# Kernel tuning notes

Measured on AMD Instinct MI355X. Metric: run time of the kernel, lower is better.

The kernel has to match this reference:

```python
"""Two-layer interleaved bidirectional hybrid encoder trunk applied to two request groups with shared weights.

Layer i uses token mixer (i mod 2): 0 -> differential attention with ALiBi (bidirectional |t-s| penalty),
1 -> grouped FNet Fourier mixing. Each mixer branch is widened Mamba-style: the single combined input
projection also emits a SiLU gate path of the branch width that multiplies the branch output before the
single output projection. Pre-RMSNorm, plain residual adds, one final RMSNorm.

Inputs : x_prompt (BATCH, SEQ, D_MODEL), x_sample (DEC_BATCH, DEC_SEQ, D_MODEL), weights.
Outputs: (y_prompt (BATCH, SEQ, D_MODEL), y_sample (DEC_BATCH, DEC_SEQ, D_MODEL)).
"""
import math
import jax, jax.numpy as jnp
from jax import lax

D_MODEL = 1024
BATCH = 1
SEQ = 16384
DEPTH = 2
DEC_BATCH = 8
DEC_SEQ = 2048

N_MIXERS = 2
N_ATTN_LAYERS = (DEPTH + 1) // 2
N_FNET_LAYERS = DEPTH // 2
DA_HEADS = 8
DA_HEAD_DIM = D_MODEL // DA_HEADS // 2
DA_V_DIM = 2 * DA_HEAD_DIM
FN_GROUPS = 8
FN_GROUP_DIM = D_MODEL // FN_GROUPS
Q_BLOCK = 128
EPS = 1e-6
SUBLN_EPS = 1e-5
LAMBDA_STD = 0.1


def lambda_init_fn(layer_idx):
    return 0.8 - 0.6 * math.exp(-0.3 * layer_idx)


def rmsnorm(x, g, eps=EPS):
    xf = x.astype(jnp.float32)
    xf = xf * lax.rsqrt(jnp.mean(xf * xf, axis=-1, keepdims=True) + eps)
    return (xf * g.astype(jnp.float32)).astype(x.dtype)


def alibi_slopes(n_heads):
    return 2.0 ** (-(8.0 / n_heads) * jnp.arange(1, n_heads + 1, dtype=jnp.float32))


def diff_attn_branch(h, w_in, w_out, lq1, lk1, lq2, lk2, subln_g, lam_init):
    B, S, D = h.shape
    H, d = DA_HEADS, DA_HEAD_DIM
    proj = h @ w_in
    q, k, v, z = jnp.split(proj, 4, axis=-1)
    q = q.reshape(B, S, H, 2, d).transpose(0, 2, 3, 1, 4)
    k = k.reshape(B, S, H, 2, d).transpose(0, 2, 3, 1, 4)
    v = v.reshape(B, S, H, DA_V_DIM).transpose(0, 2, 1, 3)
    f32 = jnp.float32
    lam = (jnp.exp(jnp.sum(lq1.astype(f32) * lk1.astype(f32)))
           - jnp.exp(jnp.sum(lq2.astype(f32) * lk2.astype(f32))) + lam_init)
    slopes = alibi_slopes(H)
    kpos = jnp.arange(S, dtype=f32)
    scale = d ** -0.5

    def block(start):
        qb = lax.dynamic_slice_in_dim(q, start, Q_BLOCK, axis=3)
        s = jnp.einsum('bhmqd,bhmkd->bhmqk', qb, k,
                       preferred_element_type=f32) * scale
        qpos = start.astype(f32) + jnp.arange(Q_BLOCK, dtype=f32)
        dist = jnp.abs(qpos[:, None] - kpos[None, :])
        s = s - (slopes[:, None, None] * dist)[None, :, None]
        p = jax.nn.softmax(s, axis=-1)
        pd = p[:, :, 0] - lam * p[:, :, 1]
        return jnp.einsum('bhqk,bhkv->bhqv', pd.astype(v.dtype), v)

    starts = jnp.arange(S // Q_BLOCK, dtype=jnp.int32) * Q_BLOCK
    o = lax.map(block, starts)
    o = o.transpose(1, 0, 3, 2, 4).reshape(B, S, H, DA_V_DIM)
    o = rmsnorm(o, subln_g, SUBLN_EPS) * (1.0 - lam_init)
    o = o.reshape(B, S, D) * jax.nn.silu(z)
    return o @ w_out


def fourier_branch(h, w_in, w_out):
    B, S, D = h.shape
    u, z = jnp.split(h @ w_in, 2, axis=-1)
    ug = u.astype(jnp.float32).reshape(B, S, FN_GROUPS, FN_GROUP_DIM)
    f = jnp.fft.fft2(ug, axes=(1, 3), norm="ortho").real
    f = f.reshape(B, S, D).astype(h.dtype)
    return (f * jax.nn.silu(z)) @ w_out


def trunk(x, attn_norm, attn_w_in, attn_lambda_q1, attn_lambda_k1, attn_lambda_q2,
          attn_lambda_k2, attn_subln, attn_w_out, fnet_norm, fnet_w_in, fnet_w_out, final_norm):
    for i in range(DEPTH):
        j = i // N_MIXERS
        if i % N_MIXERS == 0:
            h = rmsnorm(x, attn_norm[j])
            x = x + diff_attn_branch(h, attn_w_in[j], attn_w_out[j], attn_lambda_q1[j],
                                     attn_lambda_k1[j], attn_lambda_q2[j], attn_lambda_k2[j],
                                     attn_subln[j], lambda_init_fn(i))
        else:
            h = rmsnorm(x, fnet_norm[j])
            x = x + fourier_branch(h, fnet_w_in[j], fnet_w_out[j])
    return rmsnorm(x, final_norm)


def setup_inputs(seed: int = 0) -> dict:
    key = jax.random.key(seed)
    ks = jax.random.split(key, 16)
    D = D_MODEL
    na, nf = N_ATTN_LAYERS, N_FNET_LAYERS
    nrm = jax.random.normal
    return {
        "x_prompt": nrm(ks[0], (BATCH, SEQ, D), jnp.float32),
        "x_sample": nrm(ks[1], (DEC_BATCH, DEC_SEQ, D), jnp.float32),
        "attn_norm": 1.0 + 0.01 * nrm(ks[2], (na, D), jnp.float32),
        "attn_w_in": nrm(ks[3], (na, D, 4 * D), jnp.float32) * D ** -0.5,
        "attn_lambda_q1": LAMBDA_STD * nrm(ks[4], (na, DA_HEAD_DIM), jnp.float32),
        "attn_lambda_k1": LAMBDA_STD * nrm(ks[5], (na, DA_HEAD_DIM), jnp.float32),
        "attn_lambda_q2": LAMBDA_STD * nrm(ks[6], (na, DA_HEAD_DIM), jnp.float32),
        "attn_lambda_k2": LAMBDA_STD * nrm(ks[7], (na, DA_HEAD_DIM), jnp.float32),
        "attn_subln": 1.0 + 0.01 * nrm(ks[8], (na, DA_V_DIM), jnp.float32),
        "attn_w_out": nrm(ks[9], (na, D, D), jnp.float32) * D ** -0.5,
        "fnet_norm": 1.0 + 0.01 * nrm(ks[10], (nf, D), jnp.float32),
        "fnet_w_in": nrm(ks[11], (nf, D, 2 * D), jnp.float32) * D ** -0.5,
        "fnet_w_out": nrm(ks[12], (nf, D, D), jnp.float32) * D ** -0.5,
        "final_norm": 1.0 + 0.01 * nrm(ks[13], (D,), jnp.float32),
    }


def reference(x_prompt, x_sample, attn_norm, attn_w_in, attn_lambda_q1, attn_lambda_k1,
              attn_lambda_q2, attn_lambda_k2, attn_subln, attn_w_out, fnet_norm, fnet_w_in,
              fnet_w_out, final_norm):
    y_prompt = trunk(x_prompt, attn_norm, attn_w_in, attn_lambda_q1, attn_lambda_k1,
                     attn_lambda_q2, attn_lambda_k2, attn_subln, attn_w_out, fnet_norm,
                     fnet_w_in, fnet_w_out, final_norm)
    y_sample = trunk(x_sample, attn_norm, attn_w_in, attn_lambda_q1, attn_lambda_k1,
                     attn_lambda_q2, attn_lambda_k2, attn_subln, attn_w_out, fnet_norm,
                     fnet_w_in, fnet_w_out, final_norm)
    return (y_prompt, y_sample)
```

## Files before the change

kernel.hip:

```cpp
#include <hip/hip_runtime.h>
#include <hip/hip_cooperative_groups.h>
#include <cstdio>
#include <cstdint>
namespace cg = cooperative_groups;
namespace pg8 {
#define PG8_LAS __attribute__((address_space(3)))
typedef unsigned short bf16_t;
typedef short bf16x8 __attribute__((ext_vector_type(8)));
typedef float f32x4 __attribute__((ext_vector_type(4)));
typedef unsigned u32x4 __attribute__((ext_vector_type(4)));
constexpr int BM = 256, BK = 64, HALF = 128, HTB = HALF * BK * 2  , STAGE_BYTES = 8 * HTB, NXCD = 8, WGM = 8;

__host__ __device__ __forceinline__ int lds_byte(int r, int c) { const int st = (r >> 4) * 2 + (c >> 5), rr = r & 15, cc = c & 31, ob = rr * 64 + cc * 2; return st * 1024 + (ob ^ (((ob >> 9) & 1) << 5)); }
__host__ __device__ __forceinline__ void stage_rc(int b, int& R, int& C) { const int st = b / 1024, sb = b % 1024, swz = sb ^ (((sb >> 9) & 1) << 5); R = (st >> 1) * 16 + swz / 64; C = (st & 1) * 32 + (swz % 64) / 2; }
__host__ __device__ __forceinline__ int perm32(int rho) { const int n = rho >> 4, i = rho & 15; return 8 * (i >> 2) + 4 * n + (i & 3); }

struct Unit { int pm, pn; };
struct Gemm { const bf16_t* A; const bf16_t* Bt; int M, N, K, lda, ldb; };

struct StaticOrder {
    int nM, nN, nwg, G, c;
    __host__ __device__ void init(int M, int N, int G_, int c_) { nM = M / BM; nN = N / BM; nwg = nM * nN; G = G_; c = c_; }
    __host__ __device__ bool next(int i, Unit& u) const {
        const long L = (long)i * G + c; if (L >= nwg) return false;
// ... 232 lines not shown
struct Params {
    const float* xp; const float* xs; const float* attn_norm; const float* w_in0; const float* lq1; const float* lk1; const float* lq2; const float* lk2;
    const float* subln; const float* w_out0; const float* fnet_norm; const float* w_in1; const float* w_out1; const float* final_norm;
    float* out; unsigned char* ws;
};

__device__ __forceinline__ unsigned pk2(float lo, float hi) { f32x2_t v = {lo, hi}; bf16x2_t b = __builtin_convertvector(v, bf16x2_t); return __builtin_bit_cast(unsigned, b); }
__device__ __forceinline__ float bf_lo(unsigned u) { return __uint_as_float(u << 16); }
__device__ __forceinline__ float bf_hi(unsigned u) { return __uint_as_float(u & 0xffff0000u); }
__device__ __forceinline__ float wave_sum(float v) { v += __shfl_xor(v, 32); v += __shfl_xor(v, 16); v += __shfl_xor(v, 8); v += __shfl_xor(v, 4); v += __shfl_xor(v, 2); v += __shfl_xor(v, 1); return v; }
__device__ __forceinline__ float silu_f(float z) { return z / (1.0f + __expf(-z)); }
__device__ __forceinline__ int crow(int r, int hi) { return (r & 3) + 8 * (r >> 2) + 4 * hi; }
#define BLK_SYNC() __syncthreads()

struct EpiRowBf16 {
    static constexpr bool PERM = true, AFTER_DRAIN = false;
    bf16_t* b0; bf16_t* b1; bf16_t* b2; bf16_t* b3; int ld0, ld1; int split_cols; const float* rstat; int stat_is_sumsq; float scale0; unsigned* nrm;
    __device__ __forceinline__ void operator()(const pg8::f32x4 (&acc)[2][2][4][2], const pg8::Unit& u, int wr, int wc, int fr, int fq) const {
        const int row0 = u.pm * 256 + wr * 64 + fr; int colt = u.pn * 256; const int t = colt / split_cols; colt -= t * split_cols;
        bf16_t* b = (t == 0) ? b0 : (t == 1) ? b1 : (t == 2) ? b2 : b3; const int ld = (t == 0) ? ld0 : ld1; const float sc = (t == 0) ? scale0 : 1.0f;
        const int col0 = colt + wc * 32 + 8 * fq; const bool donrm = (nrm != nullptr) && (t < 2); float mx[2] = {0.f, 0.f};
#pragma unroll
        for (int ai = 0; ai < 2; ++ai)
#pragma unroll
            for (int m = 0; m < 4; ++m) {
                const int row = row0 + ai * 128 + m * 16; float rs = rstat[row];
                if (stat_is_sumsq) rs = rsqrtf(rs * (1.0f / 1024.0f) + EPS);
                rs *= sc; bf16_t* rowp = b + (size_t)row * ld + col0;
#pragma unroll
                for (int bj = 0; bj < 2; ++bj) { const pg8::f32x4 v0 = acc[ai][bj][m][0] * rs, v1 = acc[ai][bj][m][1] * rs;
                    u32x4 w; w.x = pk2(v0[0], v0[1]); w.y = pk2(v0[2], v0[3]); w.z = pk2(v1[0], v1[1]); w.w = pk2(v1[2], v1[3]);
                    *(u32x4*)(rowp + bj * 128) = w;
                    if (donrm) { float ps = (v0[0] * v0[0] + v0[1] * v0[1]) + (v0[2] * v0[2] + v0[3] * v0[3]) + (v1[0] * v1[0] + v1[1] * v1[1]) + (v1[2] * v1[2] + v1[3] * v1[3]);
                        ps += __shfl_xor(ps, 16); ps += __shfl_xor(ps, 32); mx[bj] = fmaxf(mx[bj], ps); } }
            }
        if (donrm) {
#pragma unroll
            for (int bj = 0; bj < 2; ++bj) { float v = mx[bj]; v = fmaxf(v, __shfl_xor(v, 1)); v = fmaxf(v, __shfl_xor(v, 2)); v = fmaxf(v, __shfl_xor(v, 4)); v = fmaxf(v, __shfl_xor(v, 8));
                if ((threadIdx.x & 63) == 0) atomicMax(nrm + t * 32 + ((colt + bj * 128 + wc * 32) >> 6) * 2 + (wc & 1), __float_as_uint(v)); }
        }
    }
};
struct EpiFold {
    static constexpr bool PERM = true, AFTER_DRAIN = false;
    bf16_t* O; int g;
    __device__ __forceinline__ void operator()(const pg8::f32x4 (&acc)[2][2][4][2], const pg8::Unit& u, int wr, int wc, int fr, int fq) const {
        const int col0 = u.pn * 256 + wc * 32 + 8 * fq;
#pragma unroll
        for (int ai = 0; ai < 2; ++ai)
#pragma unroll
            for (int m = 0; m < 4; ++m) {
                const int j = wr * 64 + m * 16 + fr; bf16_t* rowp = O + (size_t)(ai * 1024 + g * 128 + j) * 1024 + col0;
#pragma unroll
                for (int bj = 0; bj < 2; ++bj) { const pg8::f32x4 v0 = acc[ai][bj][m][0], v1 = acc[ai][bj][m][1];
                    u32x4 w; w.x = pk2(v0[0], v0[1]); w.y = pk2(v0[2], v0[3]); w.z = pk2(v1[0], v1[1]); w.w = pk2(v1[2], v1[3]);
                    *(u32x4*)(rowp + bj * 128) = w; }
            }
    }
};
struct EpiResid {
    static constexpr bool PERM = false, AFTER_DRAIN = false;
    const float* resA; const float* resB; float* out; bf16_t* outb; float* ss;
    __device__ __forceinline__ void operator()(const pg8::f32x4 (&acc)[2][2][4][2], const pg8::Unit& u, int wr, int wc, int fr, int fq) const {
        const int row0 = u.pm * 256 + wr * 64 + fr; const int col0 = u.pn * 256 + wc * 32 + 4 * fq;
#pragma unroll
        for (int ai = 0; ai < 2; ++ai)
#pragma unroll
            for (int m = 0; m < 4; ++m) {
                const int row = row0 + ai * 128 + m * 16;
                const float* rp = (row < SEQP) ? (resA + (size_t)row * DM) : (resB + (size_t)(row - SEQP) * DM);
                float s = 0.f;
#pragma unroll
                for (int bj = 0; bj < 2; ++bj)
#pragma unroll
                    for (int n = 0; n < 2; ++n) { const int col = col0 + bj * 128 + n * 16;
                        const pg8::f32x4 r = *(const pg8::f32x4*)(rp + col); const pg8::f32x4 v = r + acc[ai][bj][m][n];
                        *(pg8::f32x4*)(out + (size_t)row * DM + col) = v;
                        if (outb) { u32x2 w; w.x = pk2(v[0], v[1]); w.y = pk2(v[2], v[3]); *(u32x2*)(outb + (size_t)row * DM + col) = w; }
                        s += (v[0] * v[0] + v[1] * v[1]) + (v[2] * v[2] + v[3] * v[3]); }
                s += __shfl_xor(s, 16); s += __shfl_xor(s, 32);
                if (fq == 0) atomicAdd(ss + row, s);
            }
    }
};
struct OneUnit { int pn; __device__ bool next(int i, pg8::Unit& u) const { if (i > 0) return false; u.pm = 0; u.pn = pn; return true; }
    __device__ __forceinline__ void a_ready(const pg8::Unit&) const {} __device__ __forceinline__ void done(const pg8::Unit&) const {} };

__device__ __forceinline__ void transpose_item(const float* W, int ldw, const float* gain, bf16_t* WT, LAS float* scr, int item, int nblk, int lane) {
    const int kb = item / nblk, nb = item % nblk, k0 = 64 * kb, n0 = 32 * nb;
#pragma unroll 8
    for (int i = 0; i < 32; ++i) { const int kk = 2 * i + (lane >> 5); const float gk = gain ? gain[k0 + kk] : 1.0f; scr[kk * 33 + (lane & 31)] = W[(size_t)(k0 + kk) * ldw + n0 + (lane & 31)] * gk; }
    asm volatile("s_waitcnt lgkmcnt(0)" ::: "memory");
    const int c = lane & 7;
#pragma unroll
    for (int j = 0; j < 4; ++j) { const int n = (lane >> 3) + 8 * j; const LAS float* s = scr + (8 * c) * 33 + n;
        u32x4 o; o.x = pk2(s[0 * 33], s[1 * 33]); o.y = pk2(s[2 * 33], s[3 * 33]); o.z = pk2(s[4 * 33], s[5 * 33]); o.w = pk2(s[6 * 33], s[7 * 33]);
        *(u32x4*)(WT + (size_t)(n0 + n) * 1024 + k0 + 8 * c) = o; }
    asm volatile("s_waitcnt lgkmcnt(0)" ::: "memory");
}

__device__ __forceinline__ void phase0(const Params& p, LAS unsigned char* lds, bf16_t* XB) {
    const int tid = threadIdx.x, lane = tid & 63, wave = tid >> 6;
    const int gw = blockIdx.x * 8 + wave, NGW = gridDim.x * 8;
    for (int row = gw; row < MTOT; row += NGW) {
        const float* xr = (row < SEQP) ? (p.xp + (size_t)row * DM) : (p.xs + (size_t)(row - SEQP) * DM);
        f32x4 v[4]; float ss = 0.f;
#pragma unroll
        for (int i = 0; i < 4; ++i) { v[i] = *(const f32x4*)(xr + 4 * (lane + 64 * i)); ss += (v[i][0] * v[i][0] + v[i][1] * v[i][1]) + (v[i][2] * v[i][2] + v[i][3] * v[i][3]); }
        ss = wave_sum(ss);
        if (lane == 0) g_r0[row] = rsqrtf(ss * (1.0f / 1024.0f) + EPS);
#pragma unroll
        for (int i = 0; i < 4; ++i) { u32x2 w; w.x = pk2(v[i][0], v[i][1]); w.y = pk2(v[i][2], v[i][3]); *(u32x2*)(XB + (size_t)row * DM + 4 * (lane + 64 * i)) = w; }
    }
    for (int i = blockIdx.x * NTHR + tid; i < MTOT; i += gridDim.x * NTHR) { g_ss1[i] = 0.f; g_ss2[i] = 0.f; }
    if (blockIdx.x == 0 && tid < 64) { g_nrm[tid] = 0u; if (tid < 4) g_ctr[tid] = 0u; }
    if (blockIdx.x == 0) for (int i = tid; i < XCD_BAR_WORDS; i += NTHR) g_bar[i] = 0u;
    LAS float* scr = (LAS float*)(lds + wave * 8704);
    constexpr int I0 = 16 * 128, I1 = 16 * 32, NIT = I0 + 3 * I1;
    for (int it = gw; it < NIT; it += NGW) {
        int r = it;
        if (r < I0) { transpose_item(p.w_in0, 4096, p.attn_norm, g_w0t, scr, r, 128, lane); continue; } r -= I0;
        if (r < I1) { transpose_item(p.w_out0, 1024, nullptr, g_wo0t, scr, r, 32, lane); continue; } r -= I1;
        if (r < I1) { transpose_item(p.w_in1 + 1024, 2048, p.fnet_norm, g_w1t + (size_t)2048 * 1024, scr, r, 32, lane); continue; } r -= I1;
        transpose_item(p.w_out1, 1024, nullptr, g_wo1t, scr, r, 32, lane);
    }
    for (int i = blockIdx.x * NTHR + tid; i < 1024 * 256; i += gridDim.x * NTHR) {
        const int k = i >> 8, c4 = (i & 255) * 4; const f32x4 w = *(const f32x4*)(p.w_in1 + (size_t)k * 2048 + c4); const float gk = p.fnet_norm[k];
        u32x2 o; o.x = pk2(w[0] * gk, w[1] * gk); o.y = pk2(w[2] * gk, w[3] * gk); *(u32x2*)(g_ws1 + (size_t)k * 1024 + c4) = o;
    }
    for (int i = blockIdx.x * NTHR + tid; i < 256 * 128; i += gridDim.x * NTHR) {
        const int rr = i >> 7, n = i & 127, k = rr & 127, part = rr >> 7; const float th = (float)((k * n) & 127) * (6.283185307179586f / 128.0f);
        const float v = part ? sinf(th) : cosf(th); g_tab128[i] = (bf16_t)(pk2(v, 0.f) & 0xffffu);
    }
    for (int i = blockIdx.x * NTHR + tid; i < 32 * 32; i += gridDim.x * NTHR) {
        const int kk = i >> 5, j = i & 31, k1 = kk & 15, po = kk >> 4, n1 = j & 15, pi = j >> 4; const float th = (float)((k1 * n1) & 15) * (6.283185307179586f / 16.0f);
        float v; if (po == 0) v = pi ? -sinf(th) : cosf(th); else v = pi ? -cosf(th) : -sinf(th);
        g_tab16[i] = (bf16_t)(pk2(v, 0.f) & 0xffffu);
    }
}

constexpr int AT_KP = 144, AT_VP = 320, AT_K2 = 64 * AT_KP, AT_V = 2 * 64 * AT_KP, AT_STAGE = AT_V + 64 * AT_VP, AT_XP = 528;
typedef short v4i16_t __attribute__((ext_vector_type(4)));
__device__ __forceinline__ s16x4 tr_read(LAS const unsigned char* p) { return __builtin_bit_cast(s16x4, __builtin_amdgcn_ds_read_tr16_b64_v4i16((LAS v4i16_t*)p)); }
__device__ __forceinline__ bf16x8 cat8(s16x4 a, s16x4 b) { return (bf16x8){a[0], a[1], a[2], a[3], b[0], b[1], b[2], b[3]}; }
__device__ __forceinline__ bf16x8 neg8(bf16x8 a) { typedef int i32x4 __attribute__((ext_vector_type(4))); i32x4 v = __builtin_bit_cast(i32x4, a); v = v ^ (int)0x80008000; return __builtin_bit_cast(bf16x8, v); }
#define MFMA32(a, b, c) __builtin_amdgcn_mfma_f32_32x32x16_bf16((a), (b), (c), 0, 0, 0)

__device__ __forceinline__ void attn_phase(const Params& p, LAS unsigned char* lds, const bf16_t* Qb, const bf16_t* Kb, const bf16_t* Vb, const bf16_t* Zb, bf16_t* Ob, unsigned* ctr) {
    const int tid = threadIdx.x, lane = tid & 63, wave = __builtin_amdgcn_readfirstlane(tid >> 6), r32 = lane & 31, hi = lane >> 5;
    const int map = wave >> 2, qs = wave & 3;
    float lam;
    { const float a = wave_sum(p.lq1[lane] * p.lk1[lane]), b = wave_sum(p.lq2[lane] * p.lk2[lane]); lam = expf(a) - expf(b) + 0.2f; }
    const int g16 = lane >> 4, i16 = lane & 15, tq = i16 >> 2, tp = i16 & 3;
    LAS unsigned* qword = (LAS unsigned*)(lds + 2 * AT_STAGE);
    for (;;) {
        if (tid == 0) *qword = atomicAdd(ctr, 1u);
        BLK_SYNC();
        const int unit = (int)*qword;
        if (unit >= 2048) break;
        int R0s, S, h, q0;
        if (unit < 1024) { R0s = 0; S = SEQP; h = 7 - (unit >> 7); q0 = (unit & 127) * 128; }
        else { const int v = unit - 1024; h = 7 - (v >> 7); R0s = SEQP + ((v >> 4) & 7) * SEQS; S = SEQS; q0 = (v & 15) * 128; }
        const float slope2 = exp2f(-(float)(h + 1)) * LOG2E;
        const int qrow = R0s + q0 + qs * 32 + r32;
        bf16x8 qf[4];
        { const bf16_t* qp = Qb + (size_t)qrow * DM + h * 128 + map * 64 + hi * 8; const bf16_t* kp = Kb + (size_t)qrow * DM + h * 128 + map * 64 + hi * 8;
          float qq = 0.f, qk = 0.f;
#pragma unroll
          for (int st = 0; st < 4; ++st) { qf[st] = *(const bf16x8*)(qp + st * 16); const bf16x8 ks = *(const bf16x8*)(kp + st * 16);
#pragma unroll
              for (int e = 0; e < 8; ++e) { const float qv = __uint_as_float(((unsigned)(unsigned short)qf[st][e]) << 16), kv = __uint_as_float(((unsigned)(unsigned short)ks[e]) << 16); qq = __builtin_fmaf(qv, qv, qq); qk = __builtin_fmaf(qv, kv, qk); } }
          qq += __shfl_xor(qq, 32); qk += __shfl_xor(qk, 32);
#pragma unroll
          for (int sh = 1; sh < 32; sh <<= 1) { qq = fmaxf(qq, __shfl_xor(qq, sh)); qk = fminf(qk, __shfl_xor(qk, sh)); }
          LAS float* wst = (LAS float*)(lds + 2 * AT_STAGE + 64);
          if (lane == 0) { wst[wave * 2] = qq; wst[wave * 2 + 1] = qk; }
        }
        BLK_SYNC();
        int t_lo, t_hi;
        { LAS const float* wst = (LAS const float*)(lds + 2 * AT_STAGE + 64);
          float thr = -1.0e30f;
#pragma unroll
          for (int mm = 0; mm < 2; ++mm) { const int e = (2 * h + mm) * 2;
              const float kn2 = __uint_as_float(g_nrm[32 + e]) + __uint_as_float(g_nrm[32 + e + 1]);
              float qmx = 0.f, smn = 1.0e30f;
#pragma unroll
              for (int w = 0; w < 4; ++w) { qmx = fmaxf(qmx, wst[(mm * 4 + w) * 2]); smn = fminf(smn, wst[(mm * 4 + w) * 2 + 1]); }
              thr = fmaxf(thr, sqrtf(qmx * kn2) * 1.02f - smn + 0.05f); }
          thr += 25.0f - log2f(1.0f - exp2f(-slope2));
          const float dminf = fminf(fmaxf(ceilf(thr / slope2), 1.0f), 1.0e6f); const int dmin = (int)dminf;
          const int NTL = S / 64; int lo = q0 - dmin + 1; lo = lo < 0 ? 0 : lo; int hiK = q0 + 127 + dmin - 1; hiK = hiK > S - 1 ? S - 1 : hiK;
          t_lo = lo >> 6; t_hi = hiK >> 6; if (t_hi > NTL - 1) t_hi = NTL - 1; }
        const float nslope2 = -slope2;
        const float qposf = (float)(q0 + qs * 32 + r32 - 4 * hi);
        float l = 0.f;
        f32x16 o[4];
#pragma unroll
        for (int db = 0; db < 4; ++db)
#pragma unroll
            for (int r = 0; r < 16; ++r) o[db][r] = 0.f;
        const bf16_t* gsrc[4]; int ldst[4];
#pragma unroll
        for (int i = 0; i < 4; ++i) { const int c = tid + 512 * i;
            if (i < 2) { const int row = c >> 4, ch = c & 15; gsrc[i] = Kb + (size_t)(R0s + t_lo * 64 + row) * DM + h * 128 + ch * 8; ldst[i] = (ch >> 3) * AT_K2 + row * AT_KP + (ch & 7) * 16; }
            else { const int c2 = c - 1024, row = c2 >> 4, ch = c2 & 15; gsrc[i] = Vb + (size_t)(R0s + t_lo * 64 + row) * DM + h * 128 + ch * 8; ldst[i] = AT_V + row * AT_VP + ch * 16; } }
        u32x4 stg[2][4];
#pragma unroll
        for (int i = 0; i < 4; ++i) stg[0][i] = *(const u32x4*)(gsrc[i]);
        const int ntl = t_hi - t_lo + 1;
        if (ntl > 1) {
#pragma unroll
            for (int i = 0; i < 4; ++i) stg[1][i] = *(const u32x4*)(gsrc[i] + (size_t)64 * DM);
        }
#pragma unroll
        for (int i = 0; i < 4; ++i) *(LAS u32x4*)(lds + ldst[i]) = stg[0][i];
        __builtin_amdgcn_s_waitcnt(0x0F70);
        BLK_SYNC();
        for (int tt2 = 0; tt2 < ntl; tt2 += 2) {
#pragma unroll
          for (int par = 0; par < 2; ++par) {
            const int tt = tt2 + par;
            if (tt < ntl) {
            const int stage = par;
            if (tt + 2 < ntl) {
#pragma unroll
                for (int i = 0; i < 4; ++i) stg[par][i] = *(const u32x4*)(gsrc[i] + (size_t)(tt + 2) * 64 * DM);
            }
            LAS const unsigned char* Kt = lds + stage * AT_STAGE + map * AT_K2 + r32 * AT_KP + hi * 16;
            LAS const unsigned char* vbase = lds + stage * AT_STAGE + AT_V + (4 * hi + tq) * AT_VP + (16 * (g16 & 1) + 4 * tp) * 2;
            bf16x8 kf0[4], kf1[4];
#pragma unroll
            for (int st = 0; st < 4; ++st) { kf0[st] = *(LAS const bf16x8*)(Kt + st * 32); kf1[st] = *(LAS const bf16x8*)(Kt + 32 * AT_KP + st * 32); }
            __builtin_amdgcn_sched_barrier(0);
            f32x16 s0, s1;
#pragma unroll
            for (int r = 0; r < 16; ++r) { s0[r] = 0.f; s1[r] = 0.f; }
#pragma unroll
            for (int st = 0; st < 4; ++st) { s0 = MFMA32(kf0[st], qf[st], s0); s1 = MFMA32(kf1[st], qf[st], s1); }
            bf16x8 vf[2][4];
#pragma unroll
            for (int ks = 0; ks < 4; ++ks) { LAS const unsigned char* a = vbase + (16 * ks) * AT_VP; vf[0][ks] = cat8(tr_read(a), tr_read(a + 8 * AT_VP)); }
            __builtin_amdgcn_sched_barrier(0);
            const float d0 = qposf - (float)((t_lo + tt) * 64);
            float rs = 0.f;
#pragma unroll
            for (int r = 0; r < 16; ++r) { const float c = (float)((r & 3) + 8 * (r >> 2));
                s0[r] = __builtin_amdgcn_exp2f(__builtin_fmaf(nslope2, fabsf(d0 - c), s0[r]));
                s1[r] = __builtin_amdgcn_exp2f(__builtin_fmaf(nslope2, fabsf(d0 - (32.0f + c)), s1[r]));
                rs += s0[r] + s1[r]; }
            l += rs;
            bf16x8 pf[4];
#pragma unroll
            for (int s = 0; s < 2; ++s) {
                u32x4 w0, w1;
                w0.x = pk2(s0[8 * s + 0], s0[8 * s + 1]); w0.y = pk2(s0[8 * s + 2], s0[8 * s + 3]); w0.z = pk2(s0[8 * s + 4], s0[8 * s + 5]); w0.w = pk2(s0[8 * s + 6], s0[8 * s + 7]);
                w1.x = pk2(s1[8 * s + 0], s1[8 * s + 1]); w1.y = pk2(s1[8 * s + 2], s1[8 * s + 3]); w1.z = pk2(s1[8 * s + 4], s1[8 * s + 5]); w1.w = pk2(s1[8 * s + 6], s1[8 * s + 7]);
                pf[s] = __builtin_bit_cast(bf16x8, w0); pf[2 + s] = __builtin_bit_cast(bf16x8, w1);
            }
            __builtin_amdgcn_sched_barrier(0);
#pragma unroll
            for (int db = 0; db < 4; ++db) {
                if (db < 3) {
#pragma unroll
                    for (int ks = 0; ks < 4; ++ks) { LAS const unsigned char* a = vbase + (16 * ks) * AT_VP + (db + 1) * 64; vf[(db + 1) & 1][ks] = cat8(tr_read(a), tr_read(a + 8 * AT_VP)); }
                }
#pragma unroll
                for (int ks = 0; ks < 4; ++ks) o[db] = MFMA32(vf[db & 1][ks], pf[ks], o[db]);
                __builtin_amdgcn_sched_barrier(0);
            }
            if (tt + 1 < ntl) {
#pragma unroll
                for (int i = 0; i < 4; ++i) *(LAS u32x4*)(lds + (stage ^ 1) * AT_STAGE + ldst[i]) = stg[par ^ 1][i];
            }
            BLK_SYNC();
            }
          }
        }
        l += __shfl_xor(l, 32);
        const float inv = 1.0f / l;
#pragma unroll
        for (int db = 0; db < 4; ++db)
#pragma unroll
            for (int r = 0; r < 16; ++r) o[db][r] *= inv;
        LAS unsigned char* xq = lds + (qs * 32 + r32) * AT_XP;
        if (map == 1) {
#pragma unroll
            for (int db = 0; db < 4; ++db)
#pragma unroll
                for (int rg = 0; rg < 4; ++rg) { const int d = 32 * db + 8 * rg + 4 * hi;
                    *(LAS f32x4*)(xq + d * 4) = (f32x4){o[db][4 * rg], o[db][4 * rg + 1], o[db][4 * rg + 2], o[db][4 * rg + 3]}; }
        }
        BLK_SYNC();
        if (map == 0) {
            float ss = 0.f;
#pragma unroll
            for (int db = 0; db < 4; ++db)
#pragma unroll
                for (int rg = 0; rg < 4; ++rg) { const int d = 32 * db + 8 * rg + 4 * hi; const f32x4 o2 = *(LAS const f32x4*)(xq + d * 4);
#pragma unroll
                    for (int e = 0; e < 4; ++e) { const float v = o[db][4 * rg + e] - lam * o2[e]; o[db][4 * rg + e] = v; ss += v * v; } }
            ss += __shfl_xor(ss, 32);
            const float rn = rsqrtf(ss * (1.0f / 128.0f) + SUBLN_EPS) * 0.8f;
            const bf16_t* zp = Zb + (size_t)qrow * DM + h * 128; bf16_t* op = Ob + (size_t)qrow * DM + h * 128;
#pragma unroll
            for (int db = 0; db < 4; ++db)
#pragma unroll
                for (int rg = 0; rg < 4; ++rg) { const int d = 32 * db + 8 * rg + 4 * hi;
                    const f32x4 gg = *(const f32x4*)(p.subln + d); const u32x2 zz = *(const u32x2*)(zp + d);
                    const float v0 = o[db][4 * rg] * rn * gg[0] * silu_f(bf_lo(zz.x)), v1 = o[db][4 * rg + 1] * rn * gg[1] * silu_f(bf_hi(zz.x));
                    const float v2 = o[db][4 * rg + 2] * rn * gg[2] * silu_f(bf_lo(zz.y)), v3 = o[db][4 * rg + 3] * rn * gg[3] * silu_f(bf_hi(zz.y));
                    u32x2 w; w.x = pk2(v0, v1); w.y = pk2(v2, v3); *(u32x2*)(op + d) = w; }
        }
        BLK_SYNC();
    }
}

constexpr int FT_P = 320;
template <int MODE> __device__ __forceinline__ void fft_rows(int unit, int& rbase, int& cc, int& a0, int& a1, int& a2) {
    cc = unit & 7;
    if (MODE == 0) { a0 = unit >> 3; rbase = 0; a1 = 0; a2 = 0; }
    else if (MODE == 1) { a0 = unit >> 7; a1 = (unit >> 3) & 15; rbase = SEQP + a0 * SEQS; a2 = 0; }
    else { if (unit < 1024) { rbase = 0; a0 = unit >> 3; a1 = 128; } else { const int v = unit - 1024; rbase = SEQP + (v >> 7) * SEQS; a0 = (v >> 3) & 15; a1 = 16; } a2 = 0; }
}
template <int MODE> __device__ __forceinline__ const bf16_t* fft_src(const bf16_t* AB, int rbase, int cc, int a0, int a1, int rho, int ch16) {
    int grow, part;
    if (MODE == 0) { part = rho >> 7; grow = (rho & 127) * 128 + a0; }
    else if (MODE == 1) { part = (rho >> 4) & 1; grow = rbase + (rho & 15) * 128 + a1 * 8 + (rho >> 5); }
    else { part = rho >> 7; grow = rbase + a0 * 128 + (rho & 127); }
    return AB + (size_t)grow * 2048 + part * 1024 + cc * 128 + ch16 * 8;
}

template <int MODE> __device__ __forceinline__ void fft_pass(LAS unsigned char* lds, bf16_t* AB, const bf16_t* Z1, bf16_t* FG, int nunits) {
    const int tid = threadIdx.x, lane = tid & 63, wave = __builtin_amdgcn_readfirstlane(tid >> 6), r32 = lane & 31, hi = lane >> 5;
    const int g16 = lane >> 4, i16 = lane & 15, tq = i16 >> 2, tp = i16 & 3;
    const int kb = wave & 3, cbh = wave >> 2;
    bf16x8 Cf[8], Sf[8];
    if (MODE != 1) {
        const int k = 32 * kb + r32;
#pragma unroll
        for (int s = 0; s < 8; ++s) { Cf[s] = *(const bf16x8*)(g_tab128 + k * 128 + 16 * s + 8 * hi); Sf[s] = *(const bf16x8*)(g_tab128 + (128 + k) * 128 + 16 * s + 8 * hi); }
    } else {
#pragma unroll
        for (int s = 0; s < 2; ++s) Cf[s] = *(const bf16x8*)(g_tab16 + r32 * 32 + 16 * s + 8 * hi);
    }
    int unit = blockIdx.x;
    if (unit >= nunits) return;
    int rbase, cc, a0, a1, a2;
    fft_rows<MODE>(unit, rbase, cc, a0, a1, a2);
    u32x4 stg[8];
#pragma unroll
    for (int i = 0; i < 8; ++i) { const int c = tid + 512 * i; stg[i] = *(const u32x4*)fft_src<MODE>(AB, rbase, cc, a0, a1, c >> 4, c & 15); }
    __builtin_amdgcn_s_waitcnt(0x0F70);
    for (;;) {
#pragma unroll
        for (int i = 0; i < 8; ++i) { const int c = tid + 512 * i; *(LAS u32x4*)(lds + (c >> 4) * FT_P + (c & 15) * 16) = stg[i]; }
        BLK_SYNC();
        const int nunit = unit + gridDim.x; const bool has_next = nunit < nunits;
        int nrbase = 0, ncc = 0, na0 = 0, na1 = 0, na2 = 0;
        if (has_next) { fft_rows<MODE>(nunit, nrbase, ncc, na0, na1, na2);
#pragma unroll
            for (int i = 0; i < 8; ++i) { const int c = tid + 512 * i; stg[i] = *(const u32x4*)fft_src<MODE>(AB, nrbase, ncc, na0, na1, c >> 4, c & 15); } }
        if (MODE == 0) {
            const int k1 = 32 * kb + r32, n2 = a0;
            const float ph = (float)((k1 * n2) & 16383) * (1.0f / 16384.0f); const float tc = __builtin_amdgcn_cosf(ph), ts = __builtin_amdgcn_sinf(ph);
#pragma unroll 1
            for (int cbi = 0; cbi < 2; ++cbi) { const int cb = 2 * cbh + cbi;
                LAS const unsigned char* ab = lds + (8 * hi + tq) * FT_P + (32 * cb + 16 * (g16 & 1) + 4 * tp) * 2;
                f32x16 yr, yi;
#pragma unroll
                for (int r = 0; r < 16; ++r) { yr[r] = 0.f; yi[r] = 0.f; }
#pragma unroll
                for (int s = 0; s < 8; ++s) {
                    const bf16x8 af = cat8(tr_read(ab + (16 * s) * FT_P), tr_read(ab + (16 * s + 4) * FT_P));
                    const bf16x8 bf = cat8(tr_read(ab + (128 + 16 * s) * FT_P), tr_read(ab + (128 + 16 * s + 4) * FT_P));
                    const bf16x8 naf = neg8(af), nbf = neg8(bf);
                    yr = MFMA32(af, Cf[s], yr); yr = MFMA32(nbf, Sf[s], yr);
                    yi = MFMA32(naf, Sf[s], yi); yi = MFMA32(nbf, Cf[s], yi);
                }
                bf16_t* orow = AB + (size_t)(k1 * 128 + n2) * 2048 + cc * 128 + cb * 32 + 4 * hi;
#pragma unroll
                for (int rg = 0; rg < 4; ++rg) { float a[4], b[4];
#pragma unroll
                    for (int e = 0; e < 4; ++e) { const float vr = yr[4 * rg + e], vi = yi[4 * rg + e]; a[e] = vr * tc + vi * ts; b[e] = vi * tc - vr * ts; }
                    u32x2 w0, w1; w0.x = pk2(a[0], a[1]); w0.y = pk2(a[2], a[3]); w1.x = pk2(b[0], b[1]); w1.y = pk2(b[2], b[3]);
                    *(u32x2*)(orow + 8 * rg) = w0; *(u32x2*)(orow + 1024 + 8 * rg) = w1; }
            }
        } else if (MODE == 1) {
            const int k1 = r32 & 15, po = r32 >> 4, n2 = a1 * 8 + wave;
            const float ph = (float)((k1 * n2) & 2047) * (1.0f / 2048.0f); const float tc = __builtin_amdgcn_cosf(ph); float ts = __builtin_amdgcn_sinf(ph); if (po) ts = -ts;
#pragma unroll 1
            for (int cb = 0; cb < 4; ++cb) {
                LAS const unsigned char* ab = lds + (wave * 32 + 8 * hi + tq) * FT_P + (32 * cb + 16 * (g16 & 1) + 4 * tp) * 2;
                f32x16 y;
#pragma unroll
                for (int r = 0; r < 16; ++r) y[r] = 0.f;
                const bf16x8 f0 = cat8(tr_read(ab), tr_read(ab + 4 * FT_P)), f1 = cat8(tr_read(ab + 16 * FT_P), tr_read(ab + 20 * FT_P));
                y = MFMA32(f0, Cf[0], y); y = MFMA32(f1, Cf[1], y);
                bf16_t* orow = AB + (size_t)(rbase + k1 * 128 + n2) * 2048 + po * 1024 + cc * 128 + cb * 32 + 4 * hi;
#pragma unroll
                for (int rg = 0; rg < 4; ++rg) { float a[4];
#pragma unroll
                    for (int e = 0; e < 4; ++e) { const float own = y[4 * rg + e], oth = __shfl_xor(own, 16); a[e] = own * tc + oth * ts; }
                    u32x2 w0; w0.x = pk2(a[0], a[1]); w0.y = pk2(a[2], a[3]); *(u32x2*)(orow + 8 * rg) = w0; }
            }
        } else {
            const int k2 = 32 * kb + r32, k1 = a0, N1 = a1; const float nrm = (N1 == 128) ? 6.905339660024879e-4f : 1.953125e-3f;
            const size_t orow_i = (size_t)(rbase + k1 + N1 * k2);
#pragma unroll 1
            for (int cbi = 0; cbi < 2; ++cbi) { const int cb = 2 * cbh + cbi;
                LAS const unsigned char* ab = lds + (8 * hi + tq) * FT_P + (32 * cb + 16 * (g16 & 1) + 4 * tp) * 2;
                f32x16 y;
#pragma unroll
                for (int r = 0; r < 16; ++r) y[r] = 0.f;
#pragma unroll
                for (int s = 0; s < 8; ++s) {
                    const bf16x8 af = cat8(tr_read(ab + (16 * s) * FT_P), tr_read(ab + (16 * s + 4) * FT_P));
                    const bf16x8 bf = cat8(tr_read(ab + (128 + 16 * s) * FT_P), tr_read(ab + (128 + 16 * s + 4) * FT_P));
                    y = MFMA32(af, Cf[s], y); y = MFMA32(bf, Sf[s], y);
                }
                const bf16_t* zrow = Z1 + orow_i * DM + cc * 128 + cb * 32 + 4 * hi; bf16_t* orow = FG + orow_i * DM + cc * 128 + cb * 32 + 4 * hi;
#pragma unroll
                for (int rg = 0; rg < 4; ++rg) { const u32x2 zz = *(const u32x2*)(zrow + 8 * rg);
                    const float v0 = y[4 * rg] * nrm * silu_f(bf_lo(zz.x)), v1 = y[4 * rg + 1] * nrm * silu_f(bf_hi(zz.x));
                    const float v2 = y[4 * rg + 2] * nrm * silu_f(bf_lo(zz.y)), v3 = y[4 * rg + 3] * nrm * silu_f(bf_hi(zz.y));
                    u32x2 w; w.x = pk2(v0, v1); w.y = pk2(v2, v3); *(u32x2*)(orow + 8 * rg) = w; }
            }
        }
        BLK_SYNC();
        if (!has_next) break;
        unit = nunit; rbase = nrbase; cc = ncc; a0 = na0; a1 = na1; a2 = na2;
    }
}

#ifndef PROBE
#define PROBE 0
#endif
#ifndef PHM
#define PHM 0xffff
#endif
__global__ void __launch_bounds__(NTHR, 2) fwd_kernel(Params p) {
    extern __shared__ __attribute__((aligned(16))) unsigned char lds_raw[];
    LAS unsigned char* lds = (LAS unsigned char*)lds_raw;
    cg::grid_group grid = cg::this_grid();
    if (threadIdx.x < 4) ((LAS unsigned*)(lds + XB_LDS_OFF))[threadIdx.x] = 0u;
    __syncthreads();
    const size_t REG = (size_t)MTOT * DM;
    bf16_t* R0 = (bf16_t*)p.ws; bf16_t* R1 = R0 + REG; bf16_t* R2 = R1 + REG; bf16_t* R3 = R2 + REG;
    bf16_t* XB = (bf16_t*)p.out;

    if (PHM & 1) phase0(p, lds, XB);
#if PROBE & 4
    phase0(p, lds, XB);
#endif

    grid.sync();
    const XcdBarrier xbar = xcd_barrier_post(g_bar, (volatile LAS unsigned*)(lds + XB_LDS_OFF));
#if PROBE & 16
    xcd_barrier(xbar); xcd_barrier(xbar); xcd_barrier(xbar); xcd_barrier(xbar); xcd_barrier(xbar); xcd_barrier(xbar); xcd_barrier(xbar); xcd_barrier(xbar);
#endif
    if (PHM & 2) {
        pg8::Gemm gm{XB, g_w0t, MTOT, 4096, 1024, 1024, 1024}; pg8::StaticOrder S; S.init(MTOT, 4096, gridDim.x, blockIdx.x);
        EpiRowBf16 E{R0, R1, R2, R3, DM, DM, 1024, g_r0, 0, QSCALE, g_nrm};
        pg8::gemm_phase<EpiRowBf16, pg8::StaticOrder, true, true>(lds, gm, S, E);
#if PROBE & 1
        pg8::gemm_phase<EpiRowBf16, pg8::StaticOrder, true, true>(lds, gm, S, E);
#endif
    }
    xcd_barrier(xbar);
    if ((PHM & 512) && blockIdx.x < 32) {
        const int fu = blockIdx.x, g = fu >> 2; pg8::Gemm gm{g_tab128, g_ws1 + g * 128, 256, 1024, 128, 128, 1024}; OneUnit S{fu & 3}; EpiFold E{g_w1t, g};
        pg8::gemm_phase<EpiFold, OneUnit, false, true>(lds, gm, S, E);
    }
#if PROBE & 2
    attn_phase(p, lds, R0, R1, R2, R3, (bf16_t*)p.out + REG, &g_ctr[1]);
#endif
    if (PHM & 4) attn_phase(p, lds, R0, R1, R2, R3, R0, &g_ctr[0]);
    xcd_barrier(xbar);
    if (PHM & 8) {
        pg8::Gemm gm{R0, g_wo0t, MTOT, 1024, 1024, 1024, 1024}; pg8::StaticOrder S; S.init(MTOT, 1024, gridDim.x, blockIdx.x);
        EpiResid E{p.xp, p.xs, p.out, R3, g_ss1};
        pg8::gemm_phase<EpiResid, pg8::StaticOrder, true, true>(lds, gm, S, E);
#if PROBE & 1
        { EpiResid E2{p.xp, p.xs, p.out, R3, g_r0}; pg8::gemm_phase<EpiResid, pg8::StaticOrder, true, true>(lds, gm, S, E2); }
#endif
    }
    xcd_barrier(xbar);
    if (PHM & 16) {
        pg8::Gemm gm{R3, g_w1t, MTOT, 3072, 1024, 1024, 1024}; pg8::StaticOrder S; S.init(MTOT, 3072, gridDim.x, blockIdx.x);
        EpiRowBf16 E{R1, R0, R0, R0, 2048, DM, 2048, g_ss1, 1, 1.0f, nullptr};
        pg8::gemm_phase<EpiRowBf16, pg8::StaticOrder, true, true>(lds, gm, S, E);
#if PROBE & 1
        pg8::gemm_phase<EpiRowBf16, pg8::StaticOrder, true, true>(lds, gm, S, E);
#endif
    }
    xcd_barrier(xbar);
    if (PHM & 32) fft_pass<0>(lds, R1, nullptr, nullptr, 1024);
    if (PHM & 64) fft_pass<1>(lds, R1, nullptr, nullptr, 1024);
    xcd_barrier(xbar);
    if (PHM & 128) fft_pass<2>(lds, R1, R0, R3, 2048);
#if PROBE & 8
    fft_pass<2>(lds, R1, R0, R3, 2048);
#endif
    xcd_barrier(xbar);
    if (PHM & 256) {
        pg8::Gemm gm{R3, g_wo1t, MTOT, 1024, 1024, 1024, 1024}; pg8::StaticOrder S; S.init(MTOT, 1024, gridDim.x, blockIdx.x);
        EpiResid E{p.out, p.out + (size_t)SEQP * DM, p.out, nullptr, g_ss2};
        pg8::gemm_phase<EpiResid, pg8::StaticOrder, true, true>(lds, gm, S, E);
    }
    xcd_barrier(xbar);
    const int lane = threadIdx.x & 63, wave = threadIdx.x >> 6;
    for (int row = blockIdx.x * 8 + wave; row < MTOT; row += gridDim.x * 8) {
        const float rs = rsqrtf(g_ss2[row] * (1.0f / 1024.0f) + EPS); float* orow = p.out + (size_t)row * DM;
#pragma unroll
        for (int i = 0; i < 4; ++i) { const int c = 4 * (lane + 64 * i); f32x4 v = *(const f32x4*)(orow + c); const f32x4 gg = *(const f32x4*)(p.final_norm + c);
            v[0] *= rs * gg[0]; v[1] *= rs * gg[1]; v[2] *= rs * gg[2]; v[3] *= rs * gg[3]; *(f32x4*)(orow + c) = v; }
    }
}

extern "C" void kernel_launch(void* const* d_in, const int* in_sizes, int n_in, void* d_out, int out_size, void* d_ws, size_t ws_size, hipStream_t stream) {
    static int grid = 0;
    if (grid == 0) {
        int dev = 0, cus = 0, per_cu = 0;
        if (n_in != 14 || ws_size < (size_t)4 * MTOT * DM * 2) { fprintf(stderr, "kernel_launch: unexpected problem shape (n_in %d, ws %zu)\n", n_in, ws_size); grid = -1; return; }
        hipGetDevice(&dev); hipDeviceGetAttribute(&cus, hipDeviceAttributeMultiprocessorCount, dev);
        if (hipFuncSetAttribute((const void*)fwd_kernel, hipFuncAttributeMaxDynamicSharedMemorySize, LDS_TOTAL) != hipSuccess) { fprintf(stderr, "kernel_launch: hipFuncSetAttribute failed\n"); grid = -1; return; }
        if (hipOccupancyMaxActiveBlocksPerMultiprocessor(&per_cu, (const void*)fwd_kernel, NTHR, LDS_TOTAL) != hipSuccess || per_cu < 1) { fprintf(stderr, "kernel_launch: occupancy query says %d blocks per CU\n", per_cu); per_cu = 1; }
        (void)hipGetLastError();
        grid = cus * 1;
    }
    if (grid < 0) return;
    Params p{};
    p.xp = (const float*)d_in[0]; p.xs = (const float*)d_in[1]; p.attn_norm = (const float*)d_in[2]; p.w_in0 = (const float*)d_in[3];
    p.lq1 = (const float*)d_in[4]; p.lk1 = (const float*)d_in[5]; p.lq2 = (const float*)d_in[6]; p.lk2 = (const float*)d_in[7];
    p.subln = (const float*)d_in[8]; p.w_out0 = (const float*)d_in[9]; p.fnet_norm = (const float*)d_in[10]; p.w_in1 = (const float*)d_in[11];
    p.w_out1 = (const float*)d_in[12]; p.final_norm = (const float*)d_in[13];
    p.out = (float*)d_out; p.ws = (unsigned char*)d_ws;
    void* args[] = {&p};
    const hipError_t e = hipLaunchCooperativeKernel((const void*)fwd_kernel, dim3(grid), dim3(NTHR), args, LDS_TOTAL, stream);
    if (e != hipSuccess) fprintf(stderr, "kernel_launch: cooperative launch failed: %s (grid %d)\n", hipGetErrorString(e), grid);
}
```

Baseline: 1.686 ms.

## Derive ALiBi attention key-tile range from diagonal-pass row sums with triple-buffered loads

The attention phase no longer computes a q·k self-similarity bound before choosing the key-tile window. It first processes the two diagonal key tiles, then uses the minimum running softmax denominator to compute a tighter truncation distance for the remaining tiles, skipping the already-processed diagonal ones. The K/V staging moves from double to triple buffering with a single rolling register stage, and the LDS scratch word shifts accordingly. The FFT pass gains an output pointer and mask, used only by a probe path, and may cost extra argument registers.

```diff
diff --git a/kernel.hip b/kernel.hip
--- a/kernel.hip
+++ b/kernel.hip
@@ -408,7 +408,7 @@
     float lam;
     { const float a = wave_sum(p.lq1[lane] * p.lk1[lane]), b = wave_sum(p.lq2[lane] * p.lk2[lane]); lam = expf(a) - expf(b) + 0.2f; }
     const int g16 = lane >> 4, i16 = lane & 15, tq = i16 >> 2, tp = i16 & 3;
-    LAS unsigned* qword = (LAS unsigned*)(lds + 2 * AT_STAGE);
+    LAS unsigned* qword = (LAS unsigned*)(lds + 3 * AT_STAGE);
     for (;;) {
         if (tid == 0) *qword = atomicAdd(ctr, 1u);
         BLK_SYNC();
@@ -420,33 +420,19 @@
         const float slope2 = exp2f(-(float)(h + 1)) * LOG2E;
         const int qrow = R0s + q0 + qs * 32 + r32;
         bf16x8 qf[4];
-        { const bf16_t* qp = Qb + (size_t)qrow * DM + h * 128 + map * 64 + hi * 8; const bf16_t* kp = Kb + (size_t)qrow * DM + h * 128 + map * 64 + hi * 8;
-          float qq = 0.f, qk = 0.f;
-#pragma unroll
-          for (int st = 0; st < 4; ++st) { qf[st] = *(const bf16x8*)(qp + st * 16); const bf16x8 ks = *(const bf16x8*)(kp + st * 16);
-#pragma unroll
-              for (int e = 0; e < 8; ++e) { const float qv = __uint_as_float(((unsigned)(unsigned short)qf[st][e]) << 16), kv = __uint_as_float(((unsigned)(unsigned short)ks[e]) << 16); qq = __builtin_fmaf(qv, qv, qq); qk = __builtin_fmaf(qv, kv, qk); } }
-          qq += __shfl_xor(qq, 32); qk += __shfl_xor(qk, 32);
-#pragma unroll
-          for (int sh = 1; sh < 32; sh <<= 1) { qq = fmaxf(qq, __shfl_xor(qq, sh)); qk = fminf(qk, __shfl_xor(qk, sh)); }
-          LAS float* wst = (LAS float*)(lds + 2 * AT_STAGE + 64);
-          if (lane == 0) { wst[wave * 2] = qq; wst[wave * 2 + 1] = qk; }
-        }
-        BLK_SYNC();
-        int t_lo, t_hi;
-        { LAS const float* wst = (LAS const float*)(lds + 2 * AT_STAGE + 64);
-          float thr = -1.0e30f;
-#pragma unroll
-          for (int mm = 0; mm < 2; ++mm) { const int e = (2 * h + mm) * 2;
-              const float kn2 = __uint_as_float(g_nrm[32 + e]) + __uint_as_float(g_nrm[32 + e + 1]);
-              float qmx = 0.f, smn = 1.0e30f;
-#pragma unroll
-              for (int w = 0; w < 4; ++w) { qmx = fmaxf(qmx, wst[(mm * 4 + w) * 2]); smn = fminf(smn, wst[(mm * 4 + w) * 2 + 1]); }
-              thr = fmaxf(thr, sqrtf(qmx * kn2) * 1.02f - smn + 0.05f); }
-          thr += 25.0f - log2f(1.0f - exp2f(-slope2));
-          const float dminf = fminf(fmaxf(ceilf(thr / slope2), 1.0f), 1.0e6f); const int dmin = (int)dminf;
-          const int NTL = S / 64; int lo = q0 - dmin + 1; lo = lo < 0 ? 0 : lo; int hiK = q0 + 127 + dmin - 1; hiK = hiK > S - 1 ? S - 1 : hiK;
-          t_lo = lo >> 6; t_hi = hiK >> 6; if (t_hi > NTL - 1) t_hi = NTL - 1; }
+        { const bf16_t* qp = Qb + (size_t)qrow * DM + h * 128 + map * 64 + hi * 8;
+          float qq = 0.f;
+#pragma unroll
+          for (int st = 0; st < 4; ++st) { qf[st] = *(const bf16x8*)(qp + st * 16);
+#pragma unroll
+              for (int e = 0; e < 8; ++e) { const float qv = __uint_as_float(((unsigned)(unsigned short)qf[st][e]) << 16); qq = __builtin_fmaf(qv, qv, qq); } }
+          qq += __shfl_xor(qq, 32);
+#pragma unroll
+          for (int sh = 1; sh < 32; sh <<= 1) qq = fmaxf(qq, __shfl_xor(qq, sh));
+          LAS float* wst = (LAS float*)(lds + 3 * AT_STAGE + 64);
+          if (lane == 0) wst[wave * 2] = qq;
+        }
+        const int dt0 = q0 >> 6, NTLS = S / 64;
         const float nslope2 = -slope2;
         const float qposf = (float)(q0 + qs * 32 + r32 - 4 * hi);
         float l = 0.f;
@@ -455,49 +441,84 @@
         for (int db = 0; db < 4; ++db)
 #pragma unroll
             for (int r = 0; r < 16; ++r) o[db][r] = 0.f;
-        const bf16_t* gsrc[4]; int ldst[4];
-#pragma unroll
-        for (int i = 0; i < 4; ++i) { const int c = tid + 512 * i;
-            if (i < 2) { const int row = c >> 4, ch = c & 15; gsrc[i] = Kb + (size_t)(R0s + t_lo * 64 + row) * DM + h * 128 + ch * 8; ldst[i] = (ch >> 3) * AT_K2 + row * AT_KP + (ch & 7) * 16; }
-            else { const int c2 = c - 1024, row = c2 >> 4, ch = c2 & 15; gsrc[i] = Vb + (size_t)(R0s + t_lo * 64 + row) * DM + h * 128 + ch * 8; ldst[i] = AT_V + row * AT_VP + ch * 16; } }
-        u32x4 stg[2][4];
-#pragma unroll
-        for (int i = 0; i < 4; ++i) stg[0][i] = *(const u32x4*)(gsrc[i]);
-        const int ntl = t_hi - t_lo + 1;
+        const int srow = tid >> 4, sch = tid & 15;
+        const bf16_t* gk = Kb + (size_t)(R0s + srow) * DM + h * 128 + sch * 8;
+        const ptrdiff_t vk = Vb - Kb;
+        const int ldk = (sch >> 3) * AT_K2 + srow * AT_KP + (sch & 7) * 16, ldv = AT_V + srow * AT_VP + sch * 16;
+#define AT_GSRC(i) (gk + ((i) >= 2 ? vk : 0) + (size_t)(((i) & 1) * 32) * DM)
+#define AT_LDST(i) (((i) >= 2 ? ldv + ((i) & 1) * 32 * AT_VP : ldk + ((i) & 1) * 32 * AT_KP))
+        int lbase = dt0, skipat = 0x3fffffff, ntl = 2;
+#define TIDX(j) (lbase + (j) + ((lbase + (j) >= skipat) ? 2 : 0))
+#pragma unroll 1
+        for (int pass = 0; pass < 2; ++pass) {
+        if (pass == 1) {
+            float lr = l + __shfl_xor(l, 32);
+#pragma unroll
+            for (int sh = 1; sh < 32; sh <<= 1) lr = fminf(lr, __shfl_xor(lr, sh));
+            LAS float* wst = (LAS float*)(lds + 3 * AT_STAGE + 64);
+            if (lane == 0) wst[wave * 2 + 1] = lr;
+            BLK_SYNC();
+            float thr = -1.0e30f;
+#pragma unroll
+            for (int mm = 0; mm < 2; ++mm) { const int e = (2 * h + mm) * 2;
+                const float kn2 = __uint_as_float(g_nrm[32 + e]) + __uint_as_float(g_nrm[32 + e + 1]);
+                float qmx = 0.f, lmn = 1.0e30f;
+#pragma unroll
+                for (int w = 0; w < 4; ++w) { qmx = fmaxf(qmx, wst[(mm * 4 + w) * 2]); lmn = fminf(lmn, wst[(mm * 4 + w) * 2 + 1]); }
+                thr = fmaxf(thr, sqrtf(qmx * kn2) * 1.02f - log2f(lmn) + 0.05f); }
+            thr += 25.0f - log2f(1.0f - exp2f(-slope2));
+            const float dminf = fminf(fmaxf(ceilf(thr / slope2), 1.0f), 1.0e6f); const int dmin = (int)dminf;
+            int lo = q0 - dmin + 1; lo = lo < 0 ? 0 : lo; int hiK = q0 + 127 + dmin - 1; hiK = hiK > S - 1 ? S - 1 : hiK;
+            int t_lo = lo >> 6, t_hi = hiK >> 6; if (t_hi > NTLS - 1) t_hi = NTLS - 1;
+            lbase = t_lo; skipat = dt0; ntl = (t_hi - t_lo + 1) - 2;
+        }
+        if (ntl > 0) {
+        u32x4 stg[4];
+#pragma unroll
+        for (int i = 0; i < 4; ++i) stg[i] = *(const u32x4*)(AT_GSRC(i) + (size_t)TIDX(0) * 64 * DM);
+#pragma unroll
+        for (int i = 0; i < 4; ++i) *(LAS u32x4*)(lds + AT_LDST(i)) = stg[i];
         if (ntl > 1) {
 #pragma unroll
-            for (int i = 0; i < 4; ++i) stg[1][i] = *(const u32x4*)(gsrc[i] + (size_t)64 * DM);
-        }
-#pragma unroll
-        for (int i = 0; i < 4; ++i) *(LAS u32x4*)(lds + ldst[i]) = stg[0][i];
+            for (int i = 0; i < 4; ++i) stg[i] = *(const u32x4*)(AT_GSRC(i) + (size_t)TIDX(1) * 64 * DM);
+#pragma unroll
+            for (int i = 0; i < 4; ++i) *(LAS u32x4*)(lds + AT_STAGE + AT_LDST(i)) = stg[i];
+        }
+        if (ntl > 2) {
+#pragma unroll
+            for (int i = 0; i < 4; ++i) stg[i] = *(const u32x4*)(AT_GSRC(i) + (size_t)TIDX(2) * 64 * DM);
+        }
         __builtin_amdgcn_s_waitcnt(0x0F70);
         BLK_SYNC();
-        for (int tt2 = 0; tt2 < ntl; tt2 += 2) {
-#pragma unroll
-          for (int par = 0; par < 2; ++par) {
-            const int tt = tt2 + par;
-            if (tt < ntl) {
-            const int stage = par;
+        const int koff = map * AT_K2 + r32 * AT_KP + hi * 16, voff = AT_V + (4 * hi + tq) * AT_VP + (16 * (g16 & 1) + 4 * tp) * 2;
+        int soff = 0;
+        for (int tt = 0; tt < ntl; ++tt) {
+            const int s1off = (soff == 2 * AT_STAGE) ? 0 : soff + AT_STAGE, s2off = (s1off == 2 * AT_STAGE) ? 0 : s1off + AT_STAGE;
+            f32x16 s0, s1;
+#pragma unroll
+            for (int r = 0; r < 16; ++r) { s0[r] = 0.f; s1[r] = 0.f; }
+            bf16x8 kf0[4], kf1[4];
+#pragma unroll
+            for (int st = 0; st < 4; ++st) { kf0[st] = *(LAS const bf16x8*)(lds + soff + koff + st * 32); kf1[st] = *(LAS const bf16x8*)(lds + soff + koff + 32 * AT_KP + st * 32); }
+#pragma unroll
+            for (int st = 0; st < 4; ++st) s0 = MFMA32(kf0[st], qf[st], s0);
+#pragma unroll
+            for (int st = 0; st < 4; ++st) s1 = MFMA32(kf1[st], qf[st], s1);
+            __builtin_amdgcn_sched_barrier(0);
             if (tt + 2 < ntl) {
 #pragma unroll
-                for (int i = 0; i < 4; ++i) stg[par][i] = *(const u32x4*)(gsrc[i] + (size_t)(tt + 2) * 64 * DM);
-            }
-            LAS const unsigned char* Kt = lds + stage * AT_STAGE + map * AT_K2 + r32 * AT_KP + hi * 16;
-            LAS const unsigned char* vbase = lds + stage * AT_STAGE + AT_V + (4 * hi + tq) * AT_VP + (16 * (g16 & 1) + 4 * tp) * 2;
-            bf16x8 kf0[4], kf1[4];
-#pragma unroll
-            for (int st = 0; st < 4; ++st) { kf0[st] = *(LAS const bf16x8*)(Kt + st * 32); kf1[st] = *(LAS const bf16x8*)(Kt + 32 * AT_KP + st * 32); }
-            __builtin_amdgcn_sched_barrier(0);
-            f32x16 s0, s1;
-#pragma unroll
-            for (int r = 0; r < 16; ++r) { s0[r] = 0.f; s1[r] = 0.f; }
-#pragma unroll
-            for (int st = 0; st < 4; ++st) { s0 = MFMA32(kf0[st], qf[st], s0); s1 = MFMA32(kf1[st], qf[st], s1); }
+                for (int i = 0; i < 4; ++i) *(LAS u32x4*)(lds + s2off + AT_LDST(i)) = stg[i];
+            }
+            if (tt + 3 < ntl) {
+#pragma unroll
+                for (int i = 0; i < 4; ++i) stg[i] = *(const u32x4*)(AT_GSRC(i) + (size_t)TIDX(tt + 3) * 64 * DM);
+            }
+            LAS const unsigned char* vbase = lds + soff + voff;
             bf16x8 vf[2][4];
 #pragma unroll
             for (int ks = 0; ks < 4; ++ks) { LAS const unsigned char* a = vbase + (16 * ks) * AT_VP; vf[0][ks] = cat8(tr_read(a), tr_read(a + 8 * AT_VP)); }
             __builtin_amdgcn_sched_barrier(0);
-            const float d0 = qposf - (float)((t_lo + tt) * 64);
+            const float d0 = qposf - (float)(TIDX(tt) * 64);
             float rs = 0.f;
 #pragma unroll
             for (int r = 0; r < 16; ++r) { const float c = (float)((r & 3) + 8 * (r >> 2));
@@ -524,14 +545,14 @@
                 for (int ks = 0; ks < 4; ++ks) o[db] = MFMA32(vf[db & 1][ks], pf[ks], o[db]);
                 __builtin_amdgcn_sched_barrier(0);
             }
-            if (tt + 1 < ntl) {
-#pragma unroll
-                for (int i = 0; i < 4; ++i) *(LAS u32x4*)(lds + (stage ^ 1) * AT_STAGE + ldst[i]) = stg[par ^ 1][i];
-            }
             BLK_SYNC();
-            }
-          }
-        }
+            soff = s1off;
+        }
+        }
+        }
+#undef TIDX
+#undef AT_GSRC
+#undef AT_LDST
         l += __shfl_xor(l, 32);
         const float inv = 1.0f / l;
 #pragma unroll
@@ -586,7 +607,7 @@
     return AB + (size_t)grow * 2048 + part * 1024 + cc * 128 + ch16 * 8;
 }
 
-template <int MODE> __device__ __forceinline__ void fft_pass(LAS unsigned char* lds, bf16_t* AB, const bf16_t* Z1, bf16_t* FG, int nunits) {
+template <int MODE> __device__ __forceinline__ void fft_pass(LAS unsigned char* lds, bf16_t* AB, const bf16_t* Z1, bf16_t* FG, int nunits, bf16_t* OUT, const int omask) {
     const int tid = threadIdx.x, lane = tid & 63, wave = __builtin_amdgcn_readfirstlane(tid >> 6), r32 = lane & 31, hi = lane >> 5;
     const int g16 = lane >> 4, i16 = lane & 15, tq = i16 >> 2, tp = i16 & 3;
     const int kb = wave & 3, cbh = wave >> 2;
@@ -633,7 +654,7 @@
                     yr = MFMA32(af, Cf[s], yr); yr = MFMA32(nbf, Sf[s], yr);
                     yi = MFMA32(naf, Sf[s], yi); yi = MFMA32(nbf, Cf[s], yi);
                 }
-                bf16_t* orow = AB + (size_t)(k1 * 128 + n2) * 2048 + cc * 128 + cb * 32 + 4 * hi;
+                bf16_t* orow = OUT + (size_t)((k1 * 128 + n2) & omask) * 2048 + cc * 128 + cb * 32 + 4 * hi;
 #pragma unroll
                 for (int rg = 0; rg < 4; ++rg) { float a[4], b[4];
 #pragma unroll
@@ -652,7 +673,7 @@
                 for (int r = 0; r < 16; ++r) y[r] = 0.f;
                 const bf16x8 f0 = cat8(tr_read(ab), tr_read(ab + 4 * FT_P)), f1 = cat8(tr_read(ab + 16 * FT_P), tr_read(ab + 20 * FT_P));
                 y = MFMA32(f0, Cf[0], y); y = MFMA32(f1, Cf[1], y);
-                bf16_t* orow = AB + (size_t)(rbase + k1 * 128 + n2) * 2048 + po * 1024 + cc * 128 + cb * 32 + 4 * hi;
+                bf16_t* orow = OUT + (size_t)((rbase + k1 * 128 + n2) & omask) * 2048 + po * 1024 + cc * 128 + cb * 32 + 4 * hi;
 #pragma unroll
                 for (int rg = 0; rg < 4; ++rg) { float a[4];
 #pragma unroll
@@ -750,12 +771,16 @@
 #endif
     }
     xcd_barrier(xbar);
-    if (PHM & 32) fft_pass<0>(lds, R1, nullptr, nullptr, 1024);
-    if (PHM & 64) fft_pass<1>(lds, R1, nullptr, nullptr, 1024);
+#if PROBE & 64
+    fft_pass<0>(lds, R1, nullptr, nullptr, 1024, R3, 16383);
+    fft_pass<1>(lds, R1, nullptr, nullptr, 1024, R3, 16383);
+#endif
+    if (PHM & 32) fft_pass<0>(lds, R1, nullptr, nullptr, 1024, R1, 0x7fffffff);
+    if (PHM & 64) fft_pass<1>(lds, R1, nullptr, nullptr, 1024, R1, 0x7fffffff);
     xcd_barrier(xbar);
-    if (PHM & 128) fft_pass<2>(lds, R1, R0, R3, 2048);
+    if (PHM & 128) fft_pass<2>(lds, R1, R0, R3, 2048, nullptr, 0);
 #if PROBE & 8
-    fft_pass<2>(lds, R1, R0, R3, 2048);
+    fft_pass<2>(lds, R1, R0, R3, 2048, nullptr, 0);
 #endif
     xcd_barrier(xbar);
     if (PHM & 256) {
```

After: 1.643 ms. 1.03x faster.
